# Kernel tuning notes

Hardware: AMD Instinct MI355X
Metric: run time of the kernel (lower is better)

Reference implementation:

```python
import math
import jax, jax.numpy as jnp
from jax import lax
import numpy as np

D_MODEL = 1024
BATCH = 32
SEQ = 2048
DEPTH = 4
DEC_BATCH = 8
DEC_SEQ = 32
PAST_LEN = 1024

CHUNK = 64
Q_BLOCK = 128
D_MIX = D_MODEL
DA_HEADS = 4
DA_WIDTH = D_MIX // 2
DA_DV = DA_WIDTH // DA_HEADS
DA_DK = DA_DV // 2
ROT_DIM = DA_DK // 4
ROPE_THETA = 500000.0
GM_WIDTH = D_MIX - DA_WIDTH
GM_GROUPS = 4
GM_CH = GM_WIDTH // GM_GROUPS
GM_CHUNK = 128
MEM_LEN = 256
X_HEADS = 4
X_DH = D_MODEL // X_HEADS
D_FF = 2816
CONV_W = 3
EPS = 1e-6
DA_QK_COLS = DA_HEADS * 2 * DA_DK
IN_COLS = 2 * DA_QK_COLS + DA_WIDTH + 2 * GM_WIDTH
NEG = float(np.finfo(np.float32).min)


def rmsnorm(x, g):
    xf = x.astype(jnp.float32)
    y = xf * lax.rsqrt(jnp.mean(xf * xf, axis=-1, keepdims=True) + EPS)
    return (y * g.astype(jnp.float32)).astype(x.dtype)


def partial_rope(x, pos):
    half = ROT_DIM // 2
    inv = ROPE_THETA ** (-jnp.arange(half, dtype=jnp.float32) / half)
    ang = pos.astype(jnp.float32)[:, None] * inv[None, :]
    cos = jnp.cos(ang)[:, None, None, :]
    sin = jnp.sin(ang)[:, None, None, :]
    x1 = x[..., :half].astype(jnp.float32)
    x2 = x[..., half:ROT_DIM].astype(jnp.float32)
    rot = jnp.concatenate([x1 * cos - x2 * sin, x2 * cos + x1 * sin], axis=-1)
    return jnp.concatenate([rot.astype(x.dtype), x[..., ROT_DIM:]], axis=-1)


def diff_attn_block(q, k, v, q_pos, k_pos, lam):
    s = jnp.einsum('bqhmd,bkhmd->bhmqk', q, k,
                   preferred_element_type=jnp.float32) * (DA_DK ** -0.5)
    mask = (k_pos[None, :] // CHUNK) <= (q_pos[:, None] // CHUNK)
    s = jnp.where(mask, s, NEG)
    p = jax.nn.softmax(s, axis=-1)
    a = p[:, :, 0] - lam * p[:, :, 1]
    return jnp.einsum('bhqk,bkhd->bqhd', a.astype(v.dtype), v)


def diff_attention(q, k, v, q_pos, k_pos, lam):
    B, Sq = q.shape[0], q.shape[1]
    if Sq > Q_BLOCK and Sq % Q_BLOCK == 0:
        nb = Sq // Q_BLOCK
        qb = q.reshape(B, nb, Q_BLOCK, DA_HEADS, 2, DA_DK).transpose(1, 0, 2, 3, 4, 5)
        pb = q_pos.reshape(nb, Q_BLOCK)
        out = lax.map(lambda a: diff_attn_block(a[0], k, v, a[1], k_pos, lam), (qb, pb))
        return out.transpose(1, 0, 2, 3, 4).reshape(B, Sq, DA_HEADS, DA_DV)
    return diff_attn_block(q, k, v, q_pos, k_pos, lam)


def spatial_gate(u, gv, w_s, b_s):
    B, S = u.shape[0], u.shape[1]
    L = min(S, GM_CHUNK)
    n = S // L
    tri = jnp.tril(jnp.ones((L, L), dtype=bool))
    w = jnp.where(tri[None], w_s[:, :L, :L], 0.0)
    vc = gv.reshape(B, n, L, GM_GROUPS, GM_CH)
    s = jnp.einsum('gts,bnsgc->bntgc', w, vc) + b_s[:, :L].T[None, None, :, :, None]
    return u * s.reshape(B, S, GM_WIDTH)


def mem_kv(mem, norm_g, wk, wv, kg):
    B, M, _ = mem.shape
    m = rmsnorm(mem, norm_g)
    k = rmsnorm((m @ wk).reshape(B, M, X_HEADS, X_DH), kg)
    v = (m @ wv).reshape(B, M, X_HEADS, X_DH)
    return k, v


def cross_attend(h, mk, mv, wq, wo, qg):
    B, S, _ = h.shape
    q = rmsnorm((h @ wq).reshape(B, S, X_HEADS, X_DH), qg)
    s = jnp.einsum('bqhd,bkhd->bhqk', q, mk,
                   preferred_element_type=jnp.float32) * (X_DH ** -0.5)
    p = jax.nn.softmax(s, axis=-1)
    o = jnp.einsum('bhqk,bkhd->bqhd', p.astype(mv.dtype), mv).reshape(B, S, D_MODEL)
    return o @ wo


def conv_ffn(h, hist, w_up, conv_w, conv_b, w_down):
    S = h.shape[1]
    g, up = jnp.split(h @ w_up, 2, axis=-1)
    gp = jnp.concatenate([hist, g], axis=1)
    c = conv_b + sum(conv_w[j] * gp[:, j:j + S] for j in range(CONV_W))
    a = jax.nn.silu(c) * up
    return a @ w_down, gp[:, -(CONV_W - 1):]


def trunk_layer(x, pos, past_k, past_v, mem_k, mem_v, conv_hist, w, lam_init):
    B, S, _ = x.shape
    h = rmsnorm(x, w['norm_mix_g'])
    z = h @ w['w_in']
    c1 = DA_QK_COLS
    c2 = 2 * DA_QK_COLS
    c3 = c2 + DA_WIDTH
    c4 = c3 + GM_WIDTH
    q, k, v, u, gv = jnp.split(z, [c1, c2, c3, c4], axis=-1)
    q = partial_rope(rmsnorm(q.reshape(B, S, DA_HEADS, 2, DA_DK), w['da_q_norm_g']), pos)
    k = partial_rope(rmsnorm(k.reshape(B, S, DA_HEADS, 2, DA_DK), w['da_k_norm_g']), pos)
    v = v.reshape(B, S, DA_HEADS, DA_DV)
    if past_k is None:
        k_all, v_all, k_pos = k, v, pos
    else:
        k_all = jnp.concatenate([past_k, k], axis=1)
        v_all = jnp.concatenate([past_v, v], axis=1)
        k_pos = jnp.arange(past_k.shape[1] + S)
    f32 = jnp.float32
    lam = (jnp.exp(jnp.sum(w['lambda_q1'].astype(f32) * w['lambda_k1'].astype(f32)))
           - jnp.exp(jnp.sum(w['lambda_q2'].astype(f32) * w['lambda_k2'].astype(f32)))
           + lam_init)
    o = diff_attention(q, k_all, v_all, pos, k_pos, lam)
    o = (rmsnorm(o, w['da_subln_g']) * (1.0 - lam_init)).reshape(B, S, DA_WIDTH)
    u = jax.nn.gelu(u)
    gv = rmsnorm(jax.nn.gelu(gv).reshape(B, S, GM_GROUPS, GM_CH), w['gm_norm_g'])
    g_out = spatial_gate(u, gv, w['gm_w_s'], w['gm_b'])
    x = x + jnp.concatenate([o, g_out], axis=-1) @ w['w_out']
    x = x + cross_attend(rmsnorm(x, w['norm_x_g']), mem_k, mem_v,
                         w['wq_c'], w['wo_c'], w['xq_norm_g'])
    f, conv_state = conv_ffn(rmsnorm(x, w['norm_ffn_g']), conv_hist,
                             w['w_up'], w['conv_w'], w['conv_b'], w['w_down'])
    return x + f, k, v, gv, conv_state


def setup_inputs(seed: int = 0) -> dict:
    key = jax.random.key(seed)
    ks = iter(jax.random.split(key, 40))
    f32 = jnp.float32

    def nrm(shape, scale):
        return scale * jax.random.normal(next(ks), shape, f32)

    def gain(shape):
        return 1.0 + 0.05 * jax.random.normal(next(ks), shape, f32)

    return {
        'x_prompt': nrm((BATCH, SEQ, D_MODEL), 1.0),
        'x_sample': nrm((DEC_BATCH, DEC_SEQ, D_MODEL), 1.0),
        'cache_da_k': nrm((DEPTH, DEC_BATCH, PAST_LEN, DA_HEADS, 2, DA_DK), 1.0),
        'cache_da_v': nrm((DEPTH, DEC_BATCH, PAST_LEN, DA_HEADS, DA_DV), 1.0),
        'cache_mem_k': nrm((DEPTH, DEC_BATCH, MEM_LEN, X_HEADS, X_DH), 1.0),
        'cache_mem_v': nrm((DEPTH, DEC_BATCH, MEM_LEN, X_HEADS, X_DH), 1.0),
        'state_ffn_conv': nrm((DEPTH, DEC_BATCH, CONV_W - 1, D_FF), 1.0),
        'mem_prompt': nrm((BATCH, MEM_LEN, D_MODEL), 1.0),
        'norm_mix_g': gain((DEPTH, D_MODEL)),
        'w_in': nrm((DEPTH, D_MODEL, IN_COLS), D_MODEL ** -0.5),
        'da_q_norm_g': gain((DEPTH, DA_DK)),
        'da_k_norm_g': gain((DEPTH, DA_DK)),
        'lambda_q1': nrm((DEPTH, DA_DK), 0.1),
        'lambda_k1': nrm((DEPTH, DA_DK), 0.1),
        'lambda_q2': nrm((DEPTH, DA_DK), 0.1),
        'lambda_k2': nrm((DEPTH, DA_DK), 0.1),
        'da_subln_g': gain((DEPTH, DA_DV)),
        'gm_norm_g': gain((DEPTH, GM_CH)),
        'gm_w_s': nrm((DEPTH, GM_GROUPS, GM_CHUNK, GM_CHUNK), GM_CHUNK ** -0.5),
        'gm_b': nrm((DEPTH, GM_GROUPS, GM_CHUNK), 0.02),
        'w_out': nrm((DEPTH, D_MIX, D_MODEL), D_MIX ** -0.5),
        'norm_x_g': gain((DEPTH, D_MODEL)),
        'norm_mem_g': gain((DEPTH, D_MODEL)),
        'wq_c': nrm((DEPTH, D_MODEL, D_MODEL), D_MODEL ** -0.5),
        'wk_c': nrm((DEPTH, D_MODEL, D_MODEL), D_MODEL ** -0.5),
        'wv_c': nrm((DEPTH, D_MODEL, D_MODEL), D_MODEL ** -0.5),
        'wo_c': nrm((DEPTH, D_MODEL, D_MODEL), D_MODEL ** -0.5),
        'xq_norm_g': gain((DEPTH, X_DH)),
        'xk_norm_g': gain((DEPTH, X_DH)),
        'norm_ffn_g': gain((DEPTH, D_MODEL)),
        'w_up': nrm((DEPTH, D_MODEL, 2 * D_FF), D_MODEL ** -0.5),
        'conv_w': nrm((DEPTH, CONV_W, D_FF), CONV_W ** -0.5),
        'conv_b': nrm((DEPTH, D_FF), 0.02),
        'w_down': nrm((DEPTH, D_FF, D_MODEL), D_FF ** -0.5),
    }


def reference(x_prompt, x_sample, cache_da_k, cache_da_v, cache_mem_k, cache_mem_v,
              state_ffn_conv, mem_prompt, norm_mix_g, w_in, da_q_norm_g, da_k_norm_g,
              lambda_q1, lambda_k1, lambda_q2, lambda_k2, da_subln_g, gm_norm_g,
              gm_w_s, gm_b, w_out, norm_x_g, norm_mem_g, wq_c, wk_c, wv_c, wo_c,
              xq_norm_g, xk_norm_g, norm_ffn_g, w_up, conv_w, conv_b, w_down):
    S_p = x_prompt.shape[1]
    S_s = x_sample.shape[1]
    past = cache_da_k.shape[2]
    pos_p = jnp.arange(S_p)
    pos_s = past + jnp.arange(S_s)
    hist_p = jnp.zeros((x_prompt.shape[0], CONV_W - 1, D_FF), x_prompt.dtype)

    xp, xs = x_prompt, x_sample
    dk_p, dv_p, mk_p, mv_p, fc_p = [], [], [], [], []
    dk_s, dv_s, gv_s, fc_s = [], [], [], []
    for l in range(DEPTH):
        lam_init = 0.8 - 0.6 * math.exp(-0.3 * l)
        w = dict(norm_mix_g=norm_mix_g[l], w_in=w_in[l], da_q_norm_g=da_q_norm_g[l],
                 da_k_norm_g=da_k_norm_g[l], lambda_q1=lambda_q1[l], lambda_k1=lambda_k1[l],
                 lambda_q2=lambda_q2[l], lambda_k2=lambda_k2[l], da_subln_g=da_subln_g[l],
                 gm_norm_g=gm_norm_g[l], gm_w_s=gm_w_s[l], gm_b=gm_b[l], w_out=w_out[l],
                 norm_x_g=norm_x_g[l], wq_c=wq_c[l], wo_c=wo_c[l], xq_norm_g=xq_norm_g[l],
                 norm_ffn_g=norm_ffn_g[l], w_up=w_up[l], conv_w=conv_w[l],
                 conv_b=conv_b[l], w_down=w_down[l])
        mk, mv = mem_kv(mem_prompt, norm_mem_g[l], wk_c[l], wv_c[l], xk_norm_g[l])
        xp, k_new, v_new, _, conv_new = trunk_layer(
            xp, pos_p, None, None, mk, mv, hist_p, w, lam_init)
        dk_p.append(k_new); dv_p.append(v_new); mk_p.append(mk); mv_p.append(mv)
        fc_p.append(conv_new)
        xs, k_new, v_new, gv_new, conv_new = trunk_layer(
            xs, pos_s, cache_da_k[l], cache_da_v[l], cache_mem_k[l], cache_mem_v[l],
            state_ffn_conv[l], w, lam_init)
        dk_s.append(k_new); dv_s.append(v_new); gv_s.append(gv_new); fc_s.append(conv_new)

    return (xp, xs, jnp.stack(dk_p), jnp.stack(dv_p), jnp.stack(mk_p), jnp.stack(mv_p),
            jnp.stack(fc_p), jnp.stack(dk_s), jnp.stack(dv_s), jnp.stack(gv_s),
            jnp.stack(fc_s))
```

## Files before the change

kernel.hip:

```cpp
#include <hip/hip_runtime.h>
#include <hip/hip_cooperative_groups.h>
#include <cstdio>
#include <cstdint>
namespace cg = cooperative_groups;

#define LAS __attribute__((address_space(3)))
#define DI __device__ __forceinline__
typedef unsigned short bf16_t;
typedef short bf16x8 __attribute__((ext_vector_type(8)));
typedef float f32x4 __attribute__((ext_vector_type(4)));
typedef float f32x2 __attribute__((ext_vector_type(2)));
typedef float f32x16 __attribute__((ext_vector_type(16)));
typedef unsigned u32x4 __attribute__((ext_vector_type(4)));
typedef unsigned u32x2 __attribute__((ext_vector_type(2)));
typedef __bf16 bf16x2_t __attribute__((ext_vector_type(2)));

constexpr int DM = 1024, SEQ = 2048, NBATCH = 32, DEPTH = 4, RP = NBATCH * SEQ, DB = 8, DSEQ = 32, RS = DB * DSEQ, R = RP + RS;
constexpr int PAST = 1024, INC = 2560, DFF = 2816, UPC = 2 * DFF, MEMR = NBATCH * 256, NWAVES = 8, NTHR = 512;
constexpr float EPS = 1e-6f, LOG2E = 1.4426950408889634f;
constexpr float QSCALE = 0.125f * LOG2E;
constexpr float XSCALE = 0.0625f * LOG2E;

constexpr size_t O_Y = 0;
constexpr size_t O_DKP = (size_t)R * DM;
// ... 406 lines not shown
#pragma unroll
        for (int i = 0; i < 4; ++i) { const int row = row0 + i * ngw; if (row < R) { float ss = 0.f;
#pragma unroll
            for (int j = 0; j < 4; ++j) { const f32x4 x = v[i][j]; u32x2 w; w.x = pk2(x[0], x[1]); w.y = pk2(x[2], x[3]); *(u32x2*)(XB + (size_t)row * DM + 4 * lane + 256 * j) = w;
                ss += (x[0] * x[0] + x[1] * x[1]) + (x[2] * x[2] + x[3] * x[3]); }
            ss = wave_sum(ss); if (lane == 0) ssq[row] = (acc_t)(ss * SSQ_SCALE); } }
    }
    float* ssqm = (float*)(p->ws + WS_SSQM); bf16_t* MB = (bf16_t*)(p->ws + WS_MB);
    for (int row = gw; row < MEMR; row += ngw) {
        const float* src = p->in[7] + (size_t)row * DM; float ss = 0.f;
#pragma unroll
        for (int j = 0; j < 4; ++j) { const f32x4 v = *(const f32x4*)(src + 4 * lane + 256 * j);
            u32x2 w; w.x = pk2(v[0], v[1]); w.y = pk2(v[2], v[3]); *(u32x2*)(MB + (size_t)row * DM + 4 * lane + 256 * j) = w;
            ss += (v[0] * v[0] + v[1] * v[1]) + (v[2] * v[2] + v[3] * v[3]); }
        ss = wave_sum(ss); if (lane == 0) ssqm[row] = ss;
    }
    for (int i = R + gw * 64 + lane; i < DEPTH * 3 * R; i += ngw * 64) ssq[i] = 0ull;
}

DI void qk_post_row(bf16_t* Z, int row, const u32x4 w0, const u32x4 w1, const float* qg, const float* kg, float* dkp, float* dks, int lane) {
    bf16_t* ptr = Z + (size_t)row * INC + lane * 16;
    float a[8], b[8]; unpack8(w0, a); unpack8(w1, b);
    float ss = 0.f;
#pragma unroll
    for (int i = 0; i < 8; ++i) ss += a[i] * a[i] + b[i] * b[i];
    ss += __shfl_xor(ss, 1); ss += __shfl_xor(ss, 2);
    const float rs = rstd_of(ss, 1.0f / 64.f);
    const bool isq = lane < 32;
    const float* g = (isq ? qg : kg) + (lane & 3) * 16;
#pragma unroll
    for (int i = 0; i < 8; ++i) { a[i] *= rs * g[i]; b[i] *= rs * g[8 + i]; }
    const int pos = row < RP ? (row & (SEQ - 1)) : PAST + ((row - RP) & (DSEQ - 1));
    if ((lane & 3) == 0) {
        const float fp = (float)pos;
        const float hi[8] = {1.5905761719e-01f, 3.0853271484e-02f, 5.9814453125e-03f, 1.1606216431e-03f, 2.2506713867e-04f, 4.3630599976e-05f, 8.4638595581e-06f, 1.6409903765e-06f};
        const float lo[8] = {9.7325901152e-05f, 1.0491919966e-05f, 3.7404001887e-06f, 4.1998173828e-08f, 1.1940367806e-08f, 1.7352817849e-08f, 4.7125015001e-10f, 4.3588632703e-10f};
#pragma unroll
        for (int i = 0; i < 8; ++i) {
            float t = fp * hi[i]; t = t - rintf(t); t += fp * lo[i];
            const float sn = __builtin_amdgcn_sinf(t), cs = __builtin_amdgcn_cosf(t);
            const float x1 = a[i], x2 = b[i]; a[i] = x1 * cs - x2 * sn; b[i] = x2 * cs + x1 * sn; }
    }
    if (!isq) {
        float* dst = (row < RP ? dkp + (size_t)row * 512 : dks + (size_t)(row - RP) * 512) + (lane - 32) * 16;
        *(f32x4*)dst = (f32x4){a[0], a[1], a[2], a[3]}; *(f32x4*)(dst + 4) = (f32x4){a[4], a[5], a[6], a[7]};
        *(f32x4*)(dst + 8) = (f32x4){b[0], b[1], b[2], b[3]}; *(f32x4*)(dst + 12) = (f32x4){b[4], b[5], b[6], b[7]};
    } else {
#pragma unroll
        for (int i = 0; i < 8; ++i) { a[i] *= QSCALE; b[i] *= QSCALE; }
    }
    *(u32x4*)ptr = pack8(a); *(u32x4*)(ptr + 8) = pack8(b);
}
DI void qk_post_rows(bf16_t* Z, int gw, int ngw, const float* qg, const float* kg, float* dkp, float* dks, int lane) {
    for (int row = gw; row < R; row += 4 * ngw) {
        u32x4 w0[4], w1[4];
#pragma unroll
        for (int i = 0; i < 4; ++i) { const int r = row + i * ngw; if (r < R) { const bf16_t* ptr = Z + (size_t)r * INC + lane * 16; w0[i] = *(const u32x4*)ptr; w1[i] = *(const u32x4*)(ptr + 8); } }
#pragma unroll
        for (int i = 0; i < 4; ++i) { const int r = row + i * ngw; if (r < R) qk_post_row(Z, r, w0[i], w1[i], qg, kg, dkp, dks, lane); }
    }
}
DI void memk_post_row(bf16_t* MK, int row, const float* xkg, const float* xqg, float* mkp, int lane) {
    bf16_t* ptr = MK + (size_t)row * DM + lane * 16;
    const u32x4 w0 = *(const u32x4*)ptr, w1 = *(const u32x4*)(ptr + 8);
    float a[8], b[8]; unpack8(w0, a); unpack8(w1, b);
    float ss = 0.f;
#pragma unroll
    for (int i = 0; i < 8; ++i) ss += a[i] * a[i] + b[i] * b[i];
    ss += __shfl_xor(ss, 1); ss += __shfl_xor(ss, 2); ss += __shfl_xor(ss, 4); ss += __shfl_xor(ss, 8);
    const float rs = rstd_of(ss, 1.0f / 256.f);
    const int d0 = (lane & 15) * 16;
#pragma unroll
    for (int i = 0; i < 8; ++i) { a[i] *= rs * xkg[d0 + i]; b[i] *= rs * xkg[d0 + 8 + i]; }
    float* dst = mkp + (size_t)row * DM + lane * 16;
    *(f32x4*)dst = (f32x4){a[0], a[1], a[2], a[3]}; *(f32x4*)(dst + 4) = (f32x4){a[4], a[5], a[6], a[7]};
    *(f32x4*)(dst + 8) = (f32x4){b[0], b[1], b[2], b[3]}; *(f32x4*)(dst + 12) = (f32x4){b[4], b[5], b[6], b[7]};
#pragma unroll
    for (int i = 0; i < 8; ++i) { a[i] *= xqg[d0 + i]; b[i] *= xqg[d0 + 8 + i]; }
    *(u32x4*)ptr = pack8(a); *(u32x4*)(ptr + 8) = pack8(b);
}

#define MFMA32(a, b, c) __builtin_amdgcn_mfma_f32_32x32x16_bf16((a), (b), (c), 0, 0, 0)
DI int crow(int r, int hi) { return (r & 3) + 8 * (r >> 2) + 4 * hi; }

DI void gate_unit(int un, int& cached_g, const bf16_t* Z, bf16_t* H, const float* Wsl, const float* gmb, const float* gmg, LAS unsigned char* lds, int tid, int wid, int lane) {
    const int b = un >> 6, n = (un >> 2) & 15, g = un & 3, row0 = b * SEQ + n * 128;
    LAS unsigned char* Ws = lds; LAS unsigned char* Gt = lds + 128 * 272;
    if (g != cached_g) {
        cached_g = g;
        const float* wsrc = Wsl + (size_t)g * 128 * 128;
#pragma unroll
        for (int i = 0; i < 8; ++i) { const int idx = tid + NTHR * i, t = idx >> 5, s4 = (idx & 31) * 4; f32x4 v = *(const f32x4*)(wsrc + t * 128 + s4);
#pragma unroll
            for (int j = 0; j < 4; ++j) if (s4 + j > t) v[j] = 0.f;
            u32x2 w; w.x = pk2(v[0], v[1]); w.y = pk2(v[2], v[3]); *(LAS u32x2*)(Ws + t * 272 + s4 * 2) = w; }
    }
#pragma unroll
    for (int i = 0; i < 4; ++i) { const int idx = tid + NTHR * i, s = idx >> 4, ch = idx & 15;
        const u32x4 w = *(const u32x4*)(Z + (size_t)(row0 + s) * INC + 2048 + g * 128 + ch * 8); float v[8]; unpack8(w, v);
        float ss = 0.f;
#pragma unroll
        for (int j = 0; j < 8; ++j) ss += v[j] * v[j];
        ss += __shfl_xor(ss, 1); ss += __shfl_xor(ss, 2); ss += __shfl_xor(ss, 4); ss += __shfl_xor(ss, 8);
        const float rs = rstd_of(ss, 1.0f / 128.f);
#pragma unroll
        for (int j = 0; j < 8; j += 2) { const unsigned pw = pk2(v[j] * rs * gmg[ch * 8 + j], v[j + 1] * rs * gmg[ch * 8 + j + 1]);
            *(LAS bf16_t*)(Gt + (ch * 8 + j) * 272 + s * 2) = (bf16_t)(pw & 0xffffu); *(LAS bf16_t*)(Gt + (ch * 8 + j + 1) * 272 + s * 2) = (bf16_t)(pw >> 16); } }
    __syncthreads();
    const int r32 = lane & 31, hi = lane >> 5, tblk = wid & 3, cp = wid >> 2;
    f32x16 acc[2];
#pragma unroll
    for (int i = 0; i < 16; ++i) { acc[0][i] = 0.f; acc[1][i] = 0.f; }
    const int nks = 2 * (tblk + 1);
    for (int ks = 0; ks < nks; ++ks) {
        const bf16x8 bf = *(const LAS bf16x8*)(Ws + (tblk * 32 + r32) * 272 + (ks * 16 + hi * 8) * 2);
#pragma unroll
        for (int cc = 0; cc < 2; ++cc) { const bf16x8 af = *(const LAS bf16x8*)(Gt + ((2 * cp + cc) * 32 + r32) * 272 + (ks * 16 + hi * 8) * 2); acc[cc] = MFMA32(af, bf, acc[cc]); }
    }
    const int t = tblk * 32 + r32, row = row0 + t; const float bias = gmb[g * 128 + t];
#pragma unroll
    for (int cc = 0; cc < 2; ++cc)
#pragma unroll
        for (int rg = 0; rg < 4; ++rg) { const int c0 = (2 * cp + cc) * 32 + 8 * rg + 4 * hi;
            const u32x2 uw = *(const u32x2*)(Z + (size_t)row * INC + 1536 + g * 128 + c0);
            u32x2 o; o.x = pk2(bflo(uw.x) * (acc[cc][4 * rg] + bias), bfhi(uw.x) * (acc[cc][4 * rg + 1] + bias)); o.y = pk2(bflo(uw.y) * (acc[cc][4 * rg + 2] + bias), bfhi(uw.y) * (acc[cc][4 * rg + 3] + bias));
            *(u32x2*)(H + (size_t)row * DM + 512 + g * 128 + c0) = o; }
    __syncthreads();
}
DI void gate_sample_unit(int un, const bf16_t* Z, bf16_t* H, const float* Wsl, const float* gmb, const float* gmg, float* gvs, LAS unsigned char* lds, int tid, int wid, int lane) {
    const int b = un >> 2, g = un & 3, row0 = RP + b * DSEQ;
    LAS float* gvn = (LAS float*)lds;
    for (int s = wid; s < DSEQ; s += NWAVES) {
        const unsigned w = *(const unsigned*)(Z + (size_t)(row0 + s) * INC + 2048 + g * 128 + 2 * lane);
        const float v0 = bflo(w), v1 = bfhi(w); const float ss = wave_sum(v0 * v0 + v1 * v1); const float rs = rstd_of(ss, 1.0f / 128.f);
        const float n0 = v0 * rs * gmg[2 * lane], n1 = v1 * rs * gmg[2 * lane + 1];
        gvn[s * 128 + 2 * lane] = n0; gvn[s * 128 + 2 * lane + 1] = n1;
        *(f32x2*)(gvs + (size_t)(b * DSEQ + s) * 512 + g * 128 + 2 * lane) = (f32x2){n0, n1};
    }
    __syncthreads();
#pragma unroll
    for (int k = 0; k < 8; ++k) { const int idx = tid + NTHR * k, t = idx >> 7, c = idx & 127; float acc = 0.f;
        const float* wr_ = Wsl + (size_t)g * 128 * 128 + t * 128;
        for (int s = 0; s <= t; ++s) acc += wr_[s] * gvn[s * 128 + c];
        const float uu = bflo((unsigned)Z[(size_t)(row0 + t) * INC + 1536 + g * 128 + c]);
        const unsigned pw = pk2(uu * (acc + gmb[g * 128 + t]), 0.f);
        H[(size_t)(row0 + t) * DM + 512 + g * 128 + c] = (bf16_t)(pw & 0xffffu); }
    __syncthreads();
}

DI void diff_attn_unit(int b, int h, int qb, const bf16_t* Z, const bf16_t* VT, bf16_t* H, float lam, const float* subg, float oscale, LAS unsigned char* lds, int wid, int lane) {
    const int r32 = lane & 31, hi = lane >> 5, mp = wid >> 2, wq = wid & 3;
    const int qrow = b * SEQ + qb * 128 + wq * 32 + r32;
    bf16x8 qf[4];
#pragma unroll
    for (int ks = 0; ks < 4; ++ks) qf[ks] = *(const bf16x8*)(Z + (size_t)qrow * INC + h * 128 + mp * 64 + ks * 16 + hi * 8);
    const int ntile = 2 * qb + 2, mylast = 2 * qb + (wq >> 1);
    const bf16_t* kg[2]; const bf16_t* vg[2];
#pragma unroll
    for (int i = 0; i < 2; ++i) { const int q = i * 8 + wid;
        { const int row = 4 * q + (lane >> 4), c = (lane & 15) ^ (row & 15); kg[i] = Z + (size_t)(b * SEQ + row) * INC + 512 + h * 128 + c * 8; }
        { const int row = 8 * q + (lane >> 3), c = (lane & 7) ^ (row & 7); vg[i] = VT + (size_t)((b * 4 + h) * 128 + row) * SEQ + c * 8; } }
#define DA_ISSUE(t, buf) do { _Pragma("unroll") for (int i_ = 0; i_ < 2; ++i_) { \
        __builtin_amdgcn_global_load_lds((const unsigned*)(kg[i_] + (size_t)(t) * 64 * INC), (LAS unsigned*)(lds + (buf) * 32768 + (i_ * 8 + wid) * 1024), 16, 0, 0); \
        __builtin_amdgcn_global_load_lds((const unsigned*)(vg[i_] + (size_t)(t) * 64), (LAS unsigned*)(lds + (buf) * 32768 + 16384 + (i_ * 8 + wid) * 1024), 16, 0, 0); } } while (0)
    f32x16 O[4];
#pragma unroll
    for (int d = 0; d < 4; ++d)
#pragma unroll
        for (int i = 0; i < 16; ++i) O[d][i] = 0.f;
    float ls = 0.f;
    DA_ISSUE(0, 0);
    asm volatile("s_waitcnt vmcnt(0)" ::: "memory"); __syncthreads();
    for (int t = 0; t < ntile; ++t) {
        const int buf = t & 1;
        if (t + 1 < ntile) DA_ISSUE(t + 1, buf ^ 1);
        if (t <= mylast) {
            const LAS unsigned char* kb = lds + buf * 32768; const LAS unsigned char* vb = kb + 16384;
            f32x16 s0, s1;
#pragma unroll
            for (int i = 0; i < 16; ++i) { s0[i] = 0.f; s1[i] = 0.f; }
#pragma unroll
            for (int ks = 0; ks < 4; ++ks) { const int c = mp * 8 + ks * 2 + hi; const int off = r32 * 256 + ((c ^ (r32 & 15)) << 4);
                const bf16x8 a0 = *(const LAS bf16x8*)(kb + off), a1 = *(const LAS bf16x8*)(kb + 8192 + off);
                s0 = MFMA32(a0, qf[ks], s0); s1 = MFMA32(a1, qf[ks], s1); }
#pragma unroll
            for (int i = 0; i < 16; ++i) { s0[i] = __builtin_amdgcn_exp2f(s0[i]); s1[i] = __builtin_amdgcn_exp2f(s1[i]); ls += s0[i] + s1[i]; }
            bf16x8 pb[4]; u32x4 w;
            w.x = pk2(s0[0], s0[1]); w.y = pk2(s0[2], s0[3]); w.z = pk2(s0[4], s0[5]); w.w = pk2(s0[6], s0[7]); pb[0] = __builtin_bit_cast(bf16x8, w);
            w.x = pk2(s0[8], s0[9]); w.y = pk2(s0[10], s0[11]); w.z = pk2(s0[12], s0[13]); w.w = pk2(s0[14], s0[15]); pb[1] = __builtin_bit_cast(bf16x8, w);
            w.x = pk2(s1[0], s1[1]); w.y = pk2(s1[2], s1[3]); w.z = pk2(s1[4], s1[5]); w.w = pk2(s1[6], s1[7]); pb[2] = __builtin_bit_cast(bf16x8, w);
            w.x = pk2(s1[8], s1[9]); w.y = pk2(s1[10], s1[11]); w.z = pk2(s1[12], s1[13]); w.w = pk2(s1[14], s1[15]); pb[3] = __builtin_bit_cast(bf16x8, w);
#pragma unroll
            for (int d = 0; d < 4; ++d)
#pragma unroll
                for (int j = 0; j < 4; ++j) { const int row = 32 * d + r32; const LAS unsigned char* rp = vb + row * 128 + 8 * hi;
                    const u32x2 lo = *(const LAS u32x2*)(rp + (((2 * j) ^ (row & 7)) << 4)), hh = *(const LAS u32x2*)(rp + (((2 * j + 1) ^ (row & 7)) << 4));
// ... 104 lines not shown
#pragma unroll
    for (int k = 0; k < 2; ++k) { const float e = __builtin_amdgcn_exp2f(sc[k] - mx); ps[lane + 64 * k] = e; s += e; }
    s = wave_sum(s);
    asm volatile("s_waitcnt lgkmcnt(0)" ::: "memory");
    const float* cv = cmv + ((size_t)(l * DB + b) * 256 + hf * 128) * DM + h * 256 + 4 * lane;
    f32x4 acc = {0.f, 0.f, 0.f, 0.f};
#pragma unroll 1
    for (int jb = 0; jb < 128; jb += 16) { f32x4 v[16];
#pragma unroll
        for (int j = 0; j < 16; ++j) v[j] = *(const f32x4*)(cv + (size_t)(jb + j) * DM);
#pragma unroll
        for (int j = 0; j < 16; ++j) acc += v[j] * ps[jb + j]; }
    if (lane == 0) { xst[0] = mx; xst[1] = s; }
    *(LAS f32x4*)(xacc + 4 * lane) = acc;
    __syncthreads();
    { const float om = ost[0], os = ost[1]; const f32x4 oa = *(const LAS f32x4*)(oacc + 4 * lane);
      const float M = fmaxf(mx, om), f = __builtin_amdgcn_exp2f(mx - M), g = __builtin_amdgcn_exp2f(om - M);
      const float lt = hf ? os * g + s * f : s * f + os * g;
      const f32x4 n = hf ? oa * g + acc * f : acc * f + oa * g;
      const float inv = 1.0f / lt;
      if (hf == 0) { u32x2 o; o.x = pk2(n[0] * inv, n[1] * inv); o.y = pk2(n[2] * inv, n[3] * inv); *(u32x2*)(H + (size_t)row * DM + h * 256 + 4 * lane) = o; } }
}

DI void act_fix_item(int item, const bf16_t* GS, const bf16_t* US, bf16_t* A2, const float* cw, const float* cb) {
    const int cch = item % (DFF / 8), rest = item / (DFF / 8), f = rest & 1, k = rest >> 1, c0 = cch * 8, row = 64 * k + f;
    const bool seq_start = (k & 31) == 0;
    float gm2[8], gm1[8], g[8], up[8], a[8];
    if (f == 0) {
        if (seq_start) {
#pragma unroll
            for (int j = 0; j < 8; ++j) { gm2[j] = 0.f; gm1[j] = 0.f; } }
        else { unpack8(*(const u32x4*)(GS + ((size_t)(k - 1) * 4 + 0) * DFF + c0), gm2); unpack8(*(const u32x4*)(GS + ((size_t)(k - 1) * 4 + 1) * DFF + c0), gm1); }
        unpack8(*(const u32x4*)(GS + ((size_t)k * 4 + 2) * DFF + c0), g);
    } else {
        if (seq_start) {
#pragma unroll
            for (int j = 0; j < 8; ++j) gm2[j] = 0.f; }
        else unpack8(*(const u32x4*)(GS + ((size_t)(k - 1) * 4 + 1) * DFF + c0), gm2);
        unpack8(*(const u32x4*)(GS + ((size_t)k * 4 + 2) * DFF + c0), gm1); unpack8(*(const u32x4*)(GS + ((size_t)k * 4 + 3) * DFF + c0), g);
    }
    unpack8(*(const u32x4*)(US + ((size_t)k * 2 + f) * DFF + c0), up);
#pragma unroll
    for (int j = 0; j < 8; ++j) a[j] = silu_f(cb[c0 + j] + cw[c0 + j] * gm2[j] + cw[DFF + c0 + j] * gm1[j] + cw[2 * DFF + c0 + j] * g[j]) * up[j];
    *(u32x4*)(A2 + (size_t)row * DFF + c0) = pack8(a);
}
DI void act_sample_item(int item, const bf16_t* SG, bf16_t* A2s, const float* cw, const float* cb, const float* hist  ) {
    const int cch = item % (DFF / 8), sb = item / (DFF / 8), c0 = cch * 8;
    float w0[8], w1[8], w2[8], bb[8], g2[8], g1[8], g0[8], up[8];
#pragma unroll
    for (int j = 0; j < 8; ++j) { w0[j] = cw[c0 + j]; w1[j] = cw[DFF + c0 + j]; w2[j] = cw[2 * DFF + c0 + j]; bb[j] = cb[c0 + j]; }
    { const float* hp = hist + (size_t)sb * 2 * DFF + c0;
#pragma unroll
      for (int j = 0; j < 8; ++j) { g0[j] = hp[j]; g1[j] = hp[DFF + j]; } }
    for (int r = 0; r < DSEQ; ++r) {
        const bf16_t* gp = SG + (size_t)(sb * DSEQ + r) * UPC + c0;
        unpack8(*(const u32x4*)gp, g2); unpack8(*(const u32x4*)(gp + DFF), up);
        float a[8];
#pragma unroll
        for (int j = 0; j < 8; ++j) { const float c = bb[j] + w0[j] * g0[j] + w1[j] * g1[j] + w2[j] * g2[j]; a[j] = silu_f(c) * up[j]; g0[j] = g1[j]; g1[j] = g2[j]; }
        *(u32x4*)(A2s + (size_t)(sb * DSEQ + r) * DFF + c0) = pack8(a);
    }
}
#define XB_TMO      128
#define XB_XCNT(j)  (256  + 64 * (j))
#define XB_XSUB(j)  (1280 + 64 * (j))
#define XB_XGEN(j)  (2304 + 64 * (j))
#define XB_TOP      3328
#define XB_TOPGEN   3392
#define XCD_BAR_WORDS 3456
#define XB_SPIN_CAP (1u << 18)

DI unsigned xb_ld(unsigned* p)              { return __hip_atomic_load(p, __ATOMIC_RELAXED, __HIP_MEMORY_SCOPE_AGENT); }
DI unsigned xb_add(unsigned* p, unsigned v) { return __hip_atomic_fetch_add(p, v, __ATOMIC_RELAXED, __HIP_MEMORY_SCOPE_AGENT); }
DI unsigned xb_xcc_id() { return (unsigned)__builtin_amdgcn_s_getreg((3 << 11) | 20) & 0xFu; }
#define XB_SPIN(cond, bar) do { unsigned _sp = 0; while (cond) { __builtin_amdgcn_s_sleep(1); \
    if ((++_sp & 255u) == 0u) { if (xb_ld(&(bar)[XB_TMO])) break; if (_sp > XB_SPIN_CAP) { atomicAdd(&(bar)[XB_TMO], 1u); break; } } } } while (0)

struct XcdBarrier {
    unsigned* bar; unsigned x;
    volatile LAS unsigned* st;
};

DI XcdBarrier xcd_barrier_post(unsigned* bar, volatile LAS unsigned* st) {
    XcdBarrier b; b.bar = bar; b.x = xb_xcc_id(); b.st = st;
    if (threadIdx.x == 0) (void)xb_add(&bar[XB_XCNT(b.x)], 1u);
    return b;
}
DI void xcd_barrier_complete(unsigned* bar, unsigned x, unsigned& nloc, unsigned& nx) {
    const unsigned G = gridDim.x * gridDim.y * gridDim.z;
    unsigned sum, cnt, mine, sp = 0u;
    for (;;) {
        sum = 0u; cnt = 0u; mine = 0u;
#pragma unroll
        for (unsigned j = 0; j < 16; ++j) { const unsigned c = xb_ld(&bar[XB_XCNT(j)]); sum += c; cnt += (c > 0u) ? 1u : 0u; mine = (j == x) ? c : mine; }
        if (sum == G) break;
        __builtin_amdgcn_s_sleep(1);
        if ((++sp & 255u) == 0u) { if (xb_ld(&bar[XB_TMO])) break; if (sp > XB_SPIN_CAP) { atomicAdd(&bar[XB_TMO], 1u); break; } }
    }
    nloc = mine > 0u ? mine : 1u; nx = cnt > 0u ? cnt : 1u;
}

DI void xcd_barrier(const XcdBarrier& b) {
    asm volatile("s_waitcnt vmcnt(0)" ::: "memory");
    __syncthreads();
    if (threadIdx.x == 0) {
        unsigned* bar = b.bar;
        __builtin_amdgcn_s_waitcnt(0);
        unsigned nloc = b.st[0], nx = b.st[1];
        if (nloc == 0u) { xcd_barrier_complete(bar, b.x, nloc, nx); b.st[0] = nloc; b.st[1] = nx; }
        const unsigned old = xb_add(&bar[XB_XSUB(b.x)], 1u);
        const unsigned gen = old / nloc;
        if (old + 1u == (gen + 1u) * nloc) {
            __builtin_amdgcn_fence(__ATOMIC_RELEASE, "agent");
            asm volatile("s_waitcnt vmcnt(0)" ::: "memory");
            const unsigned og = xb_add(&bar[XB_TOP], 1u);
            const unsigned tg = og / nx;
            if (og + 1u == (tg + 1u) * nx) xb_add(&bar[XB_TOPGEN], 1u);
            else XB_SPIN(xb_ld(&bar[XB_TOPGEN]) == tg, bar);
            __builtin_amdgcn_fence(__ATOMIC_ACQUIRE, "agent");
            xb_add(&bar[XB_XGEN(b.x)], 1u);
            asm volatile("s_waitcnt vmcnt(0)" ::: "memory");
        } else {
            XB_SPIN(xb_ld(&bar[XB_XGEN(b.x)]) == gen, bar);
            __builtin_amdgcn_fence(__ATOMIC_ACQUIRE, "agent");
            asm volatile("s_waitcnt vmcnt(0)" ::: "memory");
        }
    }
    __syncthreads();
}

__global__ void __launch_bounds__(NTHR, 2) fwd_megakernel(Params p_unused) {
    extern __shared__ __attribute__((aligned(16))) unsigned char lds_raw[];
    LAS unsigned char* lds = (LAS unsigned char*)lds_raw;
    cg::grid_group grid = cg::this_grid();
    const int G = gridDim.x, bx = blockIdx.x, ngw = G * NWAVES;
#define LAUNDER_T int tid = threadIdx.x; asm volatile("" : "+v"(tid)); const int lane = tid & 63, wid = __builtin_amdgcn_readfirstlane(tid >> 6), gw = bx * NWAVES + wid; (void)lane; (void)gw;
    { LAUNDER_T
      if (bx == 0) { unsigned* bw = (unsigned*)(kparams()->ws + WS_BAR); for (int i = tid; i < XCD_BAR_WORDS; i += NTHR) bw[i] = 0u; }
      if (tid < 2) ((LAS unsigned*)(lds + 131072 + 256))[tid] = 0u;
      phase_prologue(lds, gw, ngw, wid, lane); }
    grid.sync();
    XcdBarrier xbar = xcd_barrier_post((unsigned*)(kparams()->ws + WS_BAR), (volatile LAS unsigned*)(lds + 131072 + 256));
#define GRID_SYNC() xcd_barrier(xbar)

#define LAUNDER_L LAUNDER_T int l = l_; asm volatile("" : "+s"(l)); const KParams p = kparams(); unsigned char* ws = p->ws; float* outp = p->out; (void)outp;
#define WL ((const bf16_t*)(ws + WS_W) + (size_t)l * WL_STRIDE)
#define SSQ(n) ((acc_t*)(ws + WS_SSQ) + (size_t)(l * 3 + (n)) * R)
    for (int l_ = 0; l_ < DEPTH; ++l_) {
        { LAUNDER_L
          { pg8::SchedStd S; S.init((const bf16_t*)(ws + WS_XB), DM, WL + WL_IN, DM, R, INC, G, bx);
            pg8::EpiIn E{(bf16_t*)(ws + WS_Z), SSQ(0), outp + O_DVP + (size_t)l * RP * 512, outp + O_DVS + (size_t)l * RS * 512, (bf16_t*)(ws + WS_VT)}; pg8::gemm_phase(lds, tid, DM, DM, DM, S, E); }
          if (l == 0) { pg8::SchedStd S; S.init((const bf16_t*)(ws + WS_MB), DM, WL + WL_K, DM, MEMR, 2 * DM, G, bx);
            pg8::EpiKV E{(bf16_t*)(ws + WS_MK), (const float*)(ws + WS_SSQM), outp + O_MVP + (size_t)l * MEMR * DM, (bf16_t*)(ws + WS_MVT)}; pg8::gemm_phase(lds, tid, DM, DM, DM, S, E); } }
        GRID_SYNC();

        { LAUNDER_L
            bf16_t* Z = (bf16_t*)(ws + WS_Z); bf16_t* H = (bf16_t*)(ws + WS_H); bf16_t* MK = (bf16_t*)(ws + WS_MK);
            float* dkp = outp + O_DKP + (size_t)l * RP * 512; float* dks = outp + O_DKS + (size_t)l * RS * 512;
            float* mkp = outp + O_MKP + (size_t)l * MEMR * DM;
            const float* qg = p->in[10] + l * 64; const float* kg = p->in[11] + l * 64;
            qk_post_rows(Z, gw, ngw, qg, kg, dkp, dks, lane);
            for (int row = gw; row < MEMR; row += ngw) memk_post_row(MK, row, p->in[28] + l * 256, p->in[27] + l * 256, mkp, lane);
            acc_t* ssqq = (acc_t*)(ws + WS_SSQQ); acc_t* lsum = (acc_t*)(ws + WS_LSUM);
            for (int i = gw * 64 + lane; i < R * 4; i += ngw * 64) ssqq[i] = 0ull;
            for (int i = gw * 64 + lane; i < RP * 4; i += ngw * 64) lsum[i] = 0ull;
            __syncthreads();
            const float* Wsl = p->in[18] + (size_t)l * 4 * 128 * 128; const float* gmb = p->in[19] + l * 512; const float* gmg = p->in[17] + l * 128;
            int cached_g = -1;
            for (int un = bx; un < NBATCH * 16 * 4; un += G) gate_unit(un, cached_g, Z, H, Wsl, gmb, gmg, lds, tid, wid, lane);
            for (int un = bx; un < DB * 4; un += G) gate_sample_unit(un, Z, H, Wsl, gmb, gmg, outp + O_GVS + (size_t)l * RS * 512, lds, tid, wid, lane);
        }
        GRID_SYNC();

        { LAUNDER_L
            const bf16_t* Z = (const bf16_t*)(ws + WS_Z); bf16_t* H = (bf16_t*)(ws + WS_H); const bf16_t* VT = (const bf16_t*)(ws + WS_VT);
            const float lam_init = lam_init_of(l);
            float lam;
            { const float a = wave_sum(p->in[12][l * 64 + lane] * p->in[13][l * 64 + lane]), b = wave_sum(p->in[14][l * 64 + lane] * p->in[15][l * 64 + lane]);
              lam = __builtin_bit_cast(float, __builtin_amdgcn_readfirstlane(__builtin_bit_cast(int, expf(a) - expf(b) + lam_init))); }
            const float* subg = p->in[16] + l * 128; const float oscale = 1.0f - lam_init;
            for (int pr = bx; pr < NBATCH * 4 * 8; pr += G) { const int bh = pr >> 3, s = pr & 7;
                diff_attn_unit(bh >> 2, bh & 3, s, Z, VT, H, lam, subg, oscale, lds, wid, lane);
                diff_attn_unit(bh >> 2, bh & 3, 15 - s, Z, VT, H, lam, subg, oscale, lds, wid, lane); }
            for (int base = bx * 4; base < RS * 4; base += G * 4) { diff_attn_sample_pair(base + (wid >> 1), wid & 1, l, p->in[2], p->in[3], outp, Z, H, lam, subg, oscale, lds, wid, lane); __syncthreads(); }
        }
        GRID_SYNC();

        { LAUNDER_L pg8::SchedStd S; S.init((const bf16_t*)(ws + WS_H), DM, WL + WL_OUT, DM, R, DM, G, bx); pg8::EpiRes E{nullptr, (bf16_t*)(ws + WS_XB), SSQ(1)}; pg8::gemm_phase(lds, tid, DM, DM, DM, S, E); }
        if (l_ + 1 < DEPTH && bx >= 4) { LAUNDER_T int ln = l_ + 1; asm volatile("" : "+s"(ln));
            convert_layer_weights(ln, 0, (LAS float*)(lds + wid * 16384), (bx - 4) * NWAVES + wid, (G - 4) * NWAVES, lane); }
        GRID_SYNC();

        { LAUNDER_L pg8::SchedStd S; S.init((const bf16_t*)(ws + WS_XB), DM, WL + WL_Q, DM, R, DM, G, bx); pg8::EpiQ E{(bf16_t*)(ws + WS_Q), SSQ(1), (acc_t*)(ws + WS_SSQQ)}; pg8::gemm_phase(lds, tid, DM, DM, DM, S, E); }
        if (l_ + 1 < DEPTH && bx >= 4) { LAUNDER_T int ln = l_ + 1; asm volatile("" : "+s"(ln));
            convert_layer_weights(ln, 1, (LAS float*)(lds + wid * 16384), (bx - 4) * NWAVES + wid, (G - 4) * NWAVES, lane); }
        GRID_SYNC();

        { LAUNDER_L
          { pg8::SchedX S{G, bx, (const char*)(ws + WS_Q), (const char*)(ws + WS_MK), (size_t)256 * DM * 2, (size_t)256 * 2}; pg8::EpiS E{(bf16_t*)(ws + WS_P), (const acc_t*)(ws + WS_SSQQ), (acc_t*)(ws + WS_LSUM)}; pg8::gemm_phase(lds, tid, 256, DM, DM, S, E); }
          for (int base = bx * 4; base < RS * 4; base += G * 4) { cross_attn_sample_pair(base + (wid >> 1), wid & 1, l, p->in[4], p->in[5], (const bf16_t*)(ws + WS_Q), (const acc_t*)(ws + WS_SSQQ), p->in[27] + l * 256, (bf16_t*)(ws + WS_H), lds, wid, lane); __syncthreads(); } }

        { LAUNDER_L pg8::SchedX S{G, bx, (const char*)(ws + WS_P), (const char*)(ws + WS_MVT), (size_t)DM * 256 * 2, (size_t)256 * 256 * 2}; pg8::EpiPV E{(bf16_t*)(ws + WS_H), (const acc_t*)(ws + WS_LSUM)}; pg8::gemm_phase(lds, tid, 256, DM, 256, S, E); }
        GRID_SYNC();

        { LAUNDER_L pg8::SchedStd S; S.init((const bf16_t*)(ws + WS_H), DM, WL + WL_O, DM, R, DM, G, bx); pg8::EpiRes E{nullptr, (bf16_t*)(ws + WS_XB), SSQ(2)}; pg8::gemm_phase(lds, tid, DM, DM, DM, S, E); }
        if (l_ + 1 < DEPTH && bx >= 4) { LAUNDER_T int ln = l_ + 1; asm volatile("" : "+s"(ln));
            convert_layer_weights(ln, 2, (LAS float*)(lds + wid * 16384), (bx - 4) * NWAVES + wid, (G - 4) * NWAVES, lane); }
        GRID_SYNC();

        { LAUNDER_L pg8::SchedStd S; S.init((const bf16_t*)(ws + WS_XB), DM, WL + WL_UP, DM, R, UPC, G, bx);
          pg8::EpiUpAct E{(bf16_t*)(ws + WS_A2), SSQ(2), (bf16_t*)(ws + WS_GS), (bf16_t*)(ws + WS_US), (bf16_t*)(ws + WS_SG), p->in[31] + (size_t)l * 3 * DFF, p->in[32] + (size_t)l * DFF,
                              outp + O_FCP + (size_t)l * NBATCH * 2 * DFF, outp + O_FCS + (size_t)l * DB * 2 * DFF}; pg8::gemm_phase(lds, tid, DM, DM, DM, S, E); }
        GRID_SYNC();

        { LAUNDER_L
// ... 38 lines not shown
```

Measured before the change: 12.33 ms.

## Batch row loads in post-processing, swizzle gate LDS, prefetch u, stage sample weights

Several independent tweaks in one change. The QK post pass now batches 8 rows of loads instead of 4, and the memory-key post pass batches 4 rows so their global loads are in flight together. The gMLP gate unit prefetches the u operand before the weight load, XOR-swizzles the transposed gate tile in LDS to reduce bank conflicts, and the sample gate path stages a 32x32 block of W_s in LDS. The FFN sample conv loads 4 rows at once. Thread and lane indices are now derived from a scalar wave id plus mbcnt, and the barrier leader check uses them too. These trade more registers, and possibly lower occupancy, for more memory-level parallelism and fewer LDS conflicts.

```diff
diff --git a/kernel.hip b/kernel.hip
--- a/kernel.hip
+++ b/kernel.hip
@@ -482,17 +482,16 @@
     *(u32x4*)ptr = pack8(a); *(u32x4*)(ptr + 8) = pack8(b);
 }
 DI void qk_post_rows(bf16_t* Z, int gw, int ngw, const float* qg, const float* kg, float* dkp, float* dks, int lane) {
-    for (int row = gw; row < R; row += 4 * ngw) {
-        u32x4 w0[4], w1[4];
-#pragma unroll
-        for (int i = 0; i < 4; ++i) { const int r = row + i * ngw; if (r < R) { const bf16_t* ptr = Z + (size_t)r * INC + lane * 16; w0[i] = *(const u32x4*)ptr; w1[i] = *(const u32x4*)(ptr + 8); } }
-#pragma unroll
-        for (int i = 0; i < 4; ++i) { const int r = row + i * ngw; if (r < R) qk_post_row(Z, r, w0[i], w1[i], qg, kg, dkp, dks, lane); }
-    }
-}
-DI void memk_post_row(bf16_t* MK, int row, const float* xkg, const float* xqg, float* mkp, int lane) {
+    for (int row = gw; row < R; row += 8 * ngw) {
+        u32x4 w0[8], w1[8];
+#pragma unroll
+        for (int i = 0; i < 8; ++i) { const int r = row + i * ngw; if (r < R) { const bf16_t* ptr = Z + (size_t)r * INC + lane * 16; w0[i] = *(const u32x4*)ptr; w1[i] = *(const u32x4*)(ptr + 8); } }
+#pragma unroll
+        for (int i = 0; i < 8; ++i) { const int r = row + i * ngw; if (r < R) qk_post_row(Z, r, w0[i], w1[i], qg, kg, dkp, dks, lane); }
+    }
+}
+DI void memk_post_row(bf16_t* MK, int row, const u32x4 w0, const u32x4 w1, const float* xkg, const float* xqg, float* mkp, int lane) {
     bf16_t* ptr = MK + (size_t)row * DM + lane * 16;
-    const u32x4 w0 = *(const u32x4*)ptr, w1 = *(const u32x4*)(ptr + 8);
     float a[8], b[8]; unpack8(w0, a); unpack8(w1, b);
     float ss = 0.f;
 #pragma unroll
@@ -510,12 +509,29 @@
     *(u32x4*)ptr = pack8(a); *(u32x4*)(ptr + 8) = pack8(b);
 }
 
+DI void memk_post_rows(bf16_t* MK, int gw, int ngw, const float* xkg, const float* xqg, float* mkp, int lane) {
+    for (int row = gw; row < MEMR; row += 4 * ngw) {
+        u32x4 w0[4], w1[4];
+#pragma unroll
+        for (int i = 0; i < 4; ++i) { const int r = row + i * ngw; if (r < MEMR) { const bf16_t* ptr = MK + (size_t)r * DM + lane * 16; w0[i] = *(const u32x4*)ptr; w1[i] = *(const u32x4*)(ptr + 8); } }
+#pragma unroll
+        for (int i = 0; i < 4; ++i) { const int r = row + i * ngw; if (r < MEMR) memk_post_row(MK, r, w0[i], w1[i], xkg, xqg, mkp, lane); }
+    }
+}
+
 #define MFMA32(a, b, c) __builtin_amdgcn_mfma_f32_32x32x16_bf16((a), (b), (c), 0, 0, 0)
 DI int crow(int r, int hi) { return (r & 3) + 8 * (r >> 2) + 4 * hi; }
 
 DI void gate_unit(int un, int& cached_g, const bf16_t* Z, bf16_t* H, const float* Wsl, const float* gmb, const float* gmg, LAS unsigned char* lds, int tid, int wid, int lane) {
     const int b = un >> 6, n = (un >> 2) & 15, g = un & 3, row0 = b * SEQ + n * 128;
     LAS unsigned char* Ws = lds; LAS unsigned char* Gt = lds + 128 * 272;
+    const int r32 = lane & 31, hi = lane >> 5, tblk = wid & 3, cp = wid >> 2;
+    const int t = tblk * 32 + r32, row = row0 + t; const float bias = gmb[g * 128 + t];
+    u32x2 uw[2][4];
+#pragma unroll
+    for (int cc = 0; cc < 2; ++cc)
+#pragma unroll
+        for (int rg = 0; rg < 4; ++rg) uw[cc][rg] = *(const u32x2*)(Z + (size_t)row * INC + 1536 + g * 128 + (2 * cp + cc) * 32 + 8 * rg + 4 * hi);
     if (g != cached_g) {
         cached_g = g;
         const float* wsrc = Wsl + (size_t)g * 128 * 128;
@@ -535,9 +551,8 @@
         const float rs = rstd_of(ss, 1.0f / 128.f);
 #pragma unroll
         for (int j = 0; j < 8; j += 2) { const unsigned pw = pk2(v[j] * rs * gmg[ch * 8 + j], v[j + 1] * rs * gmg[ch * 8 + j + 1]);
-            *(LAS bf16_t*)(Gt + (ch * 8 + j) * 272 + s * 2) = (bf16_t)(pw & 0xffffu); *(LAS bf16_t*)(Gt + (ch * 8 + j + 1) * 272 + s * 2) = (bf16_t)(pw >> 16); } }
+            *(LAS bf16_t*)(Gt + (ch * 8 + j) * 272 + ((s ^ (ch << 3)) << 1)) = (bf16_t)(pw & 0xffffu); *(LAS bf16_t*)(Gt + (ch * 8 + j + 1) * 272 + ((s ^ (ch << 3)) << 1)) = (bf16_t)(pw >> 16); } }
     __syncthreads();
-    const int r32 = lane & 31, hi = lane >> 5, tblk = wid & 3, cp = wid >> 2;
     f32x16 acc[2];
 #pragma unroll
     for (int i = 0; i < 16; ++i) { acc[0][i] = 0.f; acc[1][i] = 0.f; }
@@ -545,15 +560,14 @@
     for (int ks = 0; ks < nks; ++ks) {
         const bf16x8 bf = *(const LAS bf16x8*)(Ws + (tblk * 32 + r32) * 272 + (ks * 16 + hi * 8) * 2);
 #pragma unroll
-        for (int cc = 0; cc < 2; ++cc) { const bf16x8 af = *(const LAS bf16x8*)(Gt + ((2 * cp + cc) * 32 + r32) * 272 + (ks * 16 + hi * 8) * 2); acc[cc] = MFMA32(af, bf, acc[cc]); }
-    }
-    const int t = tblk * 32 + r32, row = row0 + t; const float bias = gmb[g * 128 + t];
+        for (int cc = 0; cc < 2; ++cc) { const int crow_ = (2 * cp + cc) * 32 + r32; const bf16x8 af = *(const LAS bf16x8*)(Gt + crow_ * 272 + (((ks * 2 + hi) ^ (crow_ >> 3)) << 4)); acc[cc] = MFMA32(af, bf, acc[cc]); }
+    }
 #pragma unroll
     for (int cc = 0; cc < 2; ++cc)
 #pragma unroll
         for (int rg = 0; rg < 4; ++rg) { const int c0 = (2 * cp + cc) * 32 + 8 * rg + 4 * hi;
-            const u32x2 uw = *(const u32x2*)(Z + (size_t)row * INC + 1536 + g * 128 + c0);
-            u32x2 o; o.x = pk2(bflo(uw.x) * (acc[cc][4 * rg] + bias), bfhi(uw.x) * (acc[cc][4 * rg + 1] + bias)); o.y = pk2(bflo(uw.y) * (acc[cc][4 * rg + 2] + bias), bfhi(uw.y) * (acc[cc][4 * rg + 3] + bias));
+            const u32x2 uv = uw[cc][rg];
+            u32x2 o; o.x = pk2(bflo(uv.x) * (acc[cc][4 * rg] + bias), bfhi(uv.x) * (acc[cc][4 * rg + 1] + bias)); o.y = pk2(bflo(uv.y) * (acc[cc][4 * rg + 2] + bias), bfhi(uv.y) * (acc[cc][4 * rg + 3] + bias));
             *(u32x2*)(H + (size_t)row * DM + 512 + g * 128 + c0) = o; }
     __syncthreads();
 }
@@ -567,11 +581,14 @@
         gvn[s * 128 + 2 * lane] = n0; gvn[s * 128 + 2 * lane + 1] = n1;
         *(f32x2*)(gvs + (size_t)(b * DSEQ + s) * 512 + g * 128 + 2 * lane) = (f32x2){n0, n1};
     }
+    LAS float* wl_ = gvn + DSEQ * 128;
+    for (int i = tid; i < DSEQ * DSEQ; i += NTHR) wl_[(i >> 5) * 33 + (i & 31)] = Wsl[(size_t)g * 128 * 128 + (i >> 5) * 128 + (i & 31)];
     __syncthreads();
 #pragma unroll
     for (int k = 0; k < 8; ++k) { const int idx = tid + NTHR * k, t = idx >> 7, c = idx & 127; float acc = 0.f;
-        const float* wr_ = Wsl + (size_t)g * 128 * 128 + t * 128;
-        for (int s = 0; s <= t; ++s) acc += wr_[s] * gvn[s * 128 + c];
+        const LAS float* wr_ = wl_ + t * 33;
+#pragma unroll 4
+        for (int s = 0; s < DSEQ; ++s) acc += (s <= t ? wr_[s] : 0.f) * gvn[s * 128 + c];
         const float uu = bflo((unsigned)Z[(size_t)(row0 + t) * INC + 1536 + g * 128 + c]);
         const unsigned pw = pk2(uu * (acc + gmb[g * 128 + t]), 0.f);
         H[(size_t)(row0 + t) * DM + 512 + g * 128 + c] = (bf16_t)(pw & 0xffffu); }
@@ -782,13 +799,17 @@
     { const float* hp = hist + (size_t)sb * 2 * DFF + c0;
 #pragma unroll
       for (int j = 0; j < 8; ++j) { g0[j] = hp[j]; g1[j] = hp[DFF + j]; } }
-    for (int r = 0; r < DSEQ; ++r) {
-        const bf16_t* gp = SG + (size_t)(sb * DSEQ + r) * UPC + c0;
-        unpack8(*(const u32x4*)gp, g2); unpack8(*(const u32x4*)(gp + DFF), up);
-        float a[8];
-#pragma unroll
-        for (int j = 0; j < 8; ++j) { const float c = bb[j] + w0[j] * g0[j] + w1[j] * g1[j] + w2[j] * g2[j]; a[j] = silu_f(c) * up[j]; g0[j] = g1[j]; g1[j] = g2[j]; }
-        *(u32x4*)(A2s + (size_t)(sb * DSEQ + r) * DFF + c0) = pack8(a);
+#pragma unroll 1
+    for (int r0 = 0; r0 < DSEQ; r0 += 4) {
+        u32x4 gw[4], uw[4];
+#pragma unroll
+        for (int i = 0; i < 4; ++i) { const bf16_t* gp = SG + (size_t)(sb * DSEQ + r0 + i) * UPC + c0; gw[i] = *(const u32x4*)gp; uw[i] = *(const u32x4*)(gp + DFF); }
+#pragma unroll
+        for (int i = 0; i < 4; ++i) { unpack8(gw[i], g2); unpack8(uw[i], up);
+            float a[8];
+#pragma unroll
+            for (int j = 0; j < 8; ++j) { const float c = bb[j] + w0[j] * g0[j] + w1[j] * g1[j] + w2[j] * g2[j]; a[j] = silu_f(c) * up[j]; g0[j] = g1[j]; g1[j] = g2[j]; }
+            *(u32x4*)(A2s + (size_t)(sb * DSEQ + r0 + i) * DFF + c0) = pack8(a); }
     }
 }
 #define XB_TMO      128
@@ -811,9 +832,10 @@
     volatile LAS unsigned* st;
 };
 
-DI XcdBarrier xcd_barrier_post(unsigned* bar, volatile LAS unsigned* st) {
+DI bool xb_tid0(int wid) { return wid == 0 && __builtin_amdgcn_mbcnt_hi(~0u, __builtin_amdgcn_mbcnt_lo(~0u, 0u)) == 0u; }
+DI XcdBarrier xcd_barrier_post(unsigned* bar, volatile LAS unsigned* st, int wid) {
     XcdBarrier b; b.bar = bar; b.x = xb_xcc_id(); b.st = st;
-    if (threadIdx.x == 0) (void)xb_add(&bar[XB_XCNT(b.x)], 1u);
+    if (xb_tid0(wid)) (void)xb_add(&bar[XB_XCNT(b.x)], 1u);
     return b;
 }
 DI void xcd_barrier_complete(unsigned* bar, unsigned x, unsigned& nloc, unsigned& nx) {
@@ -830,10 +852,10 @@
     nloc = mine > 0u ? mine : 1u; nx = cnt > 0u ? cnt : 1u;
 }
 
-DI void xcd_barrier(const XcdBarrier& b) {
+DI void xcd_barrier(const XcdBarrier& b, int wid) {
     asm volatile("s_waitcnt vmcnt(0)" ::: "memory");
     __syncthreads();
-    if (threadIdx.x == 0) {
+    if (xb_tid0(wid)) {
         unsigned* bar = b.bar;
         __builtin_amdgcn_s_waitcnt(0);
         unsigned nloc = b.st[0], nx = b.st[1];
@@ -864,14 +886,15 @@
     LAS unsigned char* lds = (LAS unsigned char*)lds_raw;
     cg::grid_group grid = cg::this_grid();
     const int G = gridDim.x, bx = blockIdx.x, ngw = G * NWAVES;
-#define LAUNDER_T int tid = threadIdx.x; asm volatile("" : "+v"(tid)); const int lane = tid & 63, wid = __builtin_amdgcn_readfirstlane(tid >> 6), gw = bx * NWAVES + wid; (void)lane; (void)gw;
+const int wid_s = __builtin_amdgcn_readfirstlane((int)threadIdx.x >> 6);
+#define LAUNDER_T int wid = wid_s; asm volatile("" : "+s"(wid)); unsigned m1_ = ~0u; asm volatile("" : "+s"(m1_)); const int lane = (int)__builtin_amdgcn_mbcnt_hi(m1_, __builtin_amdgcn_mbcnt_lo(m1_, 0u)); const int tid = (wid << 6) | lane, gw = bx * NWAVES + wid; (void)gw;
     { LAUNDER_T
       if (bx == 0) { unsigned* bw = (unsigned*)(kparams()->ws + WS_BAR); for (int i = tid; i < XCD_BAR_WORDS; i += NTHR) bw[i] = 0u; }
       if (tid < 2) ((LAS unsigned*)(lds + 131072 + 256))[tid] = 0u;
       phase_prologue(lds, gw, ngw, wid, lane); }
     grid.sync();
-    XcdBarrier xbar = xcd_barrier_post((unsigned*)(kparams()->ws + WS_BAR), (volatile LAS unsigned*)(lds + 131072 + 256));
-#define GRID_SYNC() xcd_barrier(xbar)
+    XcdBarrier xbar = xcd_barrier_post((unsigned*)(kparams()->ws + WS_BAR), (volatile LAS unsigned*)(lds + 131072 + 256), wid_s);
+#define GRID_SYNC() xcd_barrier(xbar, wid_s)
 
 #define LAUNDER_L LAUNDER_T int l = l_; asm volatile("" : "+s"(l)); const KParams p = kparams(); unsigned char* ws = p->ws; float* outp = p->out; (void)outp;
 #define WL ((const bf16_t*)(ws + WS_W) + (size_t)l * WL_STRIDE)
@@ -890,7 +913,7 @@
             float* mkp = outp + O_MKP + (size_t)l * MEMR * DM;
             const float* qg = p->in[10] + l * 64; const float* kg = p->in[11] + l * 64;
             qk_post_rows(Z, gw, ngw, qg, kg, dkp, dks, lane);
-            for (int row = gw; row < MEMR; row += ngw) memk_post_row(MK, row, p->in[28] + l * 256, p->in[27] + l * 256, mkp, lane);
+            memk_post_rows(MK, gw, ngw, p->in[28] + l * 256, p->in[27] + l * 256, mkp, lane);
             acc_t* ssqq = (acc_t*)(ws + WS_SSQQ); acc_t* lsum = (acc_t*)(ws + WS_LSUM);
             for (int i = gw * 64 + lane; i < R * 4; i += ngw * 64) ssqq[i] = 0ull;
             for (int i = gw * 64 + lane; i < RP * 4; i += ngw * 64) lsum[i] = 0ull;
```

Result: no change. 12.22 ms (-0.9%).
